# Kernel optimization log

Hardware: AMD Instinct MI355X
Metric: run time of the kernel (lower is better)

## Reference

```python
"""Hybrid decoder trunk: 2 layers of an interleaved + parallel hybrid.

Even layers: one combined input projection feeds two parallel head groups,
  (A) a causal multi-scale pooling mixer (PoolFormer style, windows 2/4/8/16) and
  (B) multi-head latent attention (DeepSeek-V3 style: low-rank q / kv latents,
      decoupled shared rotary key), whose outputs are concatenated into one
      output projection.
Odd layers: a Griffin / Hawk recurrent block (combined projection -> GeLU gate branch
  and x branch -> width-4 causal depthwise conv -> RG-LRU scan), one output projection.
Every layer then cross-attends (4 heads) into 256 memory tokens and applies a dense
SwiGLU FFN. Pre-RMSNorm before every sub-layer, plain residual adds, final RMSNorm.

Inputs:  x (BATCH, SEQ, D_MODEL) f32, mem (BATCH, 256, D_MODEL) f32,
         positions (BATCH, SEQ) int32, plus all weights.
Output:  (BATCH, SEQ, D_MODEL).
"""
import jax, jax.numpy as jnp
from jax import lax

D_MODEL = 1024
BATCH = 2
SEQ = 16384
DEPTH = 2

N_EVEN = (DEPTH + 1) // 2
N_ODD = DEPTH // 2

POOL_DIM = D_MODEL // 2
POOL_WINDOWS = (2, 4, 8, 16)
N_POOL_GROUPS = len(POOL_WINDOWS)
POOL_GROUP_DIM = POOL_DIM // N_POOL_GROUPS

MLA_HEADS = 8
QK_NOPE_DIM = 64
QK_ROPE_DIM = 32
QK_DIM = QK_NOPE_DIM + QK_ROPE_DIM
V_HEAD_DIM = 64
Q_LORA_RANK = 256
KV_LORA_RANK = 128
ROPE_BASE = 10000.0
Q_BLOCK = 128

EVEN_IN_DIM = POOL_DIM + Q_LORA_RANK + KV_LORA_RANK + QK_ROPE_DIM
EVEN_MIX_DIM = POOL_DIM + MLA_HEADS * V_HEAD_DIM

LRU_WIDTH = D_MODEL
LRU_HEADS = 4
LRU_HEAD_DIM = LRU_WIDTH // LRU_HEADS
CONV_WIDTH = 4
LRU_C = 8.0

MEM_TOKENS = 256
MEM_HEADS = 4
MEM_HEAD_DIM = D_MODEL // MEM_HEADS

D_FF = -(-8 * D_MODEL // (3 * 256)) * 256

RMS_EPS = 1e-6
NEG_INF = -1e30


def rms_norm(x, g):
    xf = x.astype(jnp.float32)
    y = xf * lax.rsqrt(jnp.mean(xf * xf, axis=-1, keepdims=True) + RMS_EPS)
    return (y * g).astype(x.dtype)


def rope_tables(positions):
    inv_freq = ROPE_BASE ** (-jnp.arange(0, QK_ROPE_DIM, 2, dtype=jnp.float32) / QK_ROPE_DIM)
    ang = positions.astype(jnp.float32)[..., None] * inv_freq
    return jnp.cos(ang), jnp.sin(ang)


def apply_rope(t, cos, sin):
    t1, t2 = jnp.split(t.astype(jnp.float32), 2, axis=-1)
    out = jnp.concatenate([t1 * cos - t2 * sin, t2 * cos + t1 * sin], axis=-1)
    return out.astype(t.dtype)


def pool_mixer(u, pool_w, pool_scale):
    B, S, _ = u.shape
    ug = u.reshape(B, S, N_POOL_GROUPS, POOL_GROUP_DIM)
    uf = ug.astype(jnp.float32)
    csum = jnp.concatenate([jnp.zeros((B, 1, N_POOL_GROUPS, POOL_GROUP_DIM), jnp.float32),
                            jnp.cumsum(uf, axis=1)], axis=1)
    t = jnp.arange(S)
    means = []
    for g, w in enumerate(POOL_WINDOWS):
        lo = jnp.maximum(t + 1 - w, 0)
        win_sum = csum[:, 1:, g] - csum[:, lo, g]
        cnt = jnp.minimum(t + 1, w).astype(jnp.float32)
        means.append(win_sum / cnt[None, :, None])
    pooled = (jnp.stack(means, axis=2) - uf).astype(u.dtype)
    y = jnp.einsum('bsgc,gcd->bsgd', pooled, pool_w).reshape(B, S, POOL_DIM)
    return y * pool_scale.astype(y.dtype)


def mla_causal_attention(q_nope, q_rope, k_nope, k_rope, v):
    B, S, H, _ = q_nope.shape
    nb = S // Q_BLOCK
    qn = q_nope.reshape(B, nb, Q_BLOCK, H, QK_NOPE_DIM).transpose(1, 0, 2, 3, 4)
    qr = q_rope.reshape(B, nb, Q_BLOCK, H, QK_ROPE_DIM).transpose(1, 0, 2, 3, 4)
    starts = jnp.arange(nb, dtype=jnp.int32) * Q_BLOCK
    kpos = jnp.arange(S, dtype=jnp.int32)
    scale = QK_DIM ** -0.5

    def one_block(args):
        qn_b, qr_b, start = args
        s = (jnp.einsum('bqhd,bkhd->bhqk', qn_b, k_nope).astype(jnp.float32)
             + jnp.einsum('bqhr,bkr->bhqk', qr_b, k_rope).astype(jnp.float32)) * scale
        qpos = start + jnp.arange(Q_BLOCK, dtype=jnp.int32)
        mask = kpos[None, :] <= qpos[:, None]
        s = jnp.where(mask[None, None], s, NEG_INF)
        p = jax.nn.softmax(s, axis=-1).astype(v.dtype)
        return jnp.einsum('bhqk,bkhd->bqhd', p, v)

    out = lax.map(one_block, (qn, qr, starts))
    return out.transpose(1, 0, 2, 3, 4).reshape(B, S, H * V_HEAD_DIM)


def even_mixer(h, cos, sin, w_in, pool_w, pool_scale, q_norm, w_q_up, kv_norm, w_kv_up, w_out):
    B, S, _ = h.shape
    z = h @ w_in
    u, cq, ckv, kr = jnp.split(z, [POOL_DIM, POOL_DIM + Q_LORA_RANK,
                                   POOL_DIM + Q_LORA_RANK + KV_LORA_RANK], axis=-1)
    y_pool = pool_mixer(u, pool_w, pool_scale)
    q = (rms_norm(cq, q_norm) @ w_q_up).reshape(B, S, MLA_HEADS, QK_DIM)
    q_nope, q_rope = jnp.split(q, [QK_NOPE_DIM], axis=-1)
    kv = (rms_norm(ckv, kv_norm) @ w_kv_up).reshape(B, S, MLA_HEADS, QK_NOPE_DIM + V_HEAD_DIM)
    k_nope, v = jnp.split(kv, [QK_NOPE_DIM], axis=-1)
    q_rope = apply_rope(q_rope, cos[:, :, None, :], sin[:, :, None, :])
    k_rope = apply_rope(kr, cos, sin)
    y_att = mla_causal_attention(q_nope, q_rope, k_nope, k_rope, v)
    return jnp.concatenate([y_pool, y_att], axis=-1) @ w_out


def causal_depthwise_conv(xb, conv_w, conv_b):
    y = lax.conv_general_dilated(xb, conv_w[:, None, :].astype(xb.dtype), window_strides=(1,),
                                 padding=((CONV_WIDTH - 1, 0),),
                                 dimension_numbers=('NWC', 'WIO', 'NWC'),
                                 feature_group_count=xb.shape[-1])
    return y + conv_b.astype(y.dtype)


def linear_scan_combine(c1, c2):
    a1, b1 = c1
    a2, b2 = c2
    return a1 * a2, a2 * b1 + b2


def odd_mixer(h, reset, w_in, conv_w, conv_b, w_rgate, b_rgate, w_igate, b_igate, lam, w_out):
    B, S, _ = h.shape
    z = h @ w_in
    gate_branch, xb = jnp.split(z, [LRU_WIDTH], axis=-1)
    xb = causal_depthwise_conv(xb, conv_w, conv_b)
    xg = xb.reshape(B, S, LRU_HEADS, LRU_HEAD_DIM)
    r = jax.nn.sigmoid(jnp.einsum('bshc,hcd->bshd', xg, w_rgate).reshape(B, S, LRU_WIDTH) + b_rgate)
    i = jax.nn.sigmoid(jnp.einsum('bshc,hcd->bshd', xg, w_igate).reshape(B, S, LRU_WIDTH) + b_igate)
    log_a = -LRU_C * r.astype(jnp.float32) * jax.nn.softplus(-lam.astype(jnp.float32))
    a = jnp.exp(log_a)
    mult = jnp.sqrt(jnp.maximum(-jnp.expm1(2.0 * log_a), 0.0))
    a = jnp.where(reset, 0.0, a)
    mult = jnp.where(reset, 1.0, mult)
    b = mult * (i * xb).astype(jnp.float32)
    _, hseq = lax.associative_scan(linear_scan_combine, (a, b), axis=1)
    y = jax.nn.gelu(gate_branch) * hseq.astype(h.dtype)
    return y @ w_out


def mem_cross_attention(h, mem, norm_mem, w_q, w_kv, w_o):
    B, S, _ = h.shape
    m = rms_norm(mem, norm_mem)
    q = (h @ w_q).reshape(B, S, MEM_HEADS, MEM_HEAD_DIM)
    k, v = jnp.split(m @ w_kv, 2, axis=-1)
    k = k.reshape(B, -1, MEM_HEADS, MEM_HEAD_DIM)
    v = v.reshape(B, -1, MEM_HEADS, MEM_HEAD_DIM)
    s = jnp.einsum('bqhd,bkhd->bhqk', q, k).astype(jnp.float32) * (MEM_HEAD_DIM ** -0.5)
    p = jax.nn.softmax(s, axis=-1).astype(v.dtype)
    o = jnp.einsum('bhqk,bkhd->bqhd', p, v).reshape(B, S, D_MODEL)
    return o @ w_o


def swiglu(h, w_gate_up, w_down):
    g, u = jnp.split(h @ w_gate_up, 2, axis=-1)
    return (jax.nn.silu(g) * u) @ w_down


def setup_inputs(seed: int = 0) -> dict:
    key = jax.random.key(seed)
    ks = iter(jax.random.split(key, 48))
    f32 = jnp.float32

    def w(shape, fan_in):
        return jax.random.normal(next(ks), shape, f32) * fan_in ** -0.5

    def gain(shape):
        return 1.0 + 0.02 * jax.random.normal(next(ks), shape, f32)

    def bias(shape):
        return 0.02 * jax.random.normal(next(ks), shape, f32)

    E, O, L = N_EVEN, N_ODD, DEPTH
    x = jax.random.normal(next(ks), (BATCH, SEQ, D_MODEL), f32)
    mem = jax.random.normal(next(ks), (BATCH, MEM_TOKENS, D_MODEL), f32)
    positions = jnp.broadcast_to(jnp.arange(SEQ, dtype=jnp.int32), (BATCH, SEQ))
    a_c = jax.random.uniform(next(ks), (O, LRU_WIDTH), f32, 0.9, 0.999)
    s_l = a_c ** (1.0 / LRU_C)
    lam = jnp.log(s_l) - jnp.log1p(-s_l)
    return {
        "x": x,
        "mem": mem,
        "positions": positions,
        "ev_norm": gain((E, D_MODEL)),
        "ev_w_in": w((E, D_MODEL, EVEN_IN_DIM), D_MODEL),
        "ev_pool_w": w((E, N_POOL_GROUPS, POOL_GROUP_DIM, POOL_GROUP_DIM), POOL_GROUP_DIM),
        "ev_pool_scale": gain((E, POOL_DIM)),
        "ev_q_norm": gain((E, Q_LORA_RANK)),
        "ev_w_q_up": w((E, Q_LORA_RANK, MLA_HEADS * QK_DIM), Q_LORA_RANK),
        "ev_kv_norm": gain((E, KV_LORA_RANK)),
        "ev_w_kv_up": w((E, KV_LORA_RANK, MLA_HEADS * (QK_NOPE_DIM + V_HEAD_DIM)), KV_LORA_RANK),
        "ev_w_out": w((E, EVEN_MIX_DIM, D_MODEL), EVEN_MIX_DIM),
        "od_norm": gain((O, D_MODEL)),
        "od_w_in": w((O, D_MODEL, 2 * LRU_WIDTH), D_MODEL),
        "od_conv_w": w((O, CONV_WIDTH, LRU_WIDTH), CONV_WIDTH),
        "od_conv_b": bias((O, LRU_WIDTH)),
        "od_w_rgate": w((O, LRU_HEADS, LRU_HEAD_DIM, LRU_HEAD_DIM), LRU_HEAD_DIM),
        "od_b_rgate": bias((O, LRU_WIDTH)),
        "od_w_igate": w((O, LRU_HEADS, LRU_HEAD_DIM, LRU_HEAD_DIM), LRU_HEAD_DIM),
        "od_b_igate": bias((O, LRU_WIDTH)),
        "od_lambda": lam,
        "od_w_out": w((O, LRU_WIDTH, D_MODEL), LRU_WIDTH),
        "xa_norm_x": gain((L, D_MODEL)),
        "xa_norm_mem": gain((L, D_MODEL)),
        "xa_w_q": w((L, D_MODEL, D_MODEL), D_MODEL),
        "xa_w_kv": w((L, D_MODEL, 2 * D_MODEL), D_MODEL),
        "xa_w_o": w((L, D_MODEL, D_MODEL), D_MODEL),
        "ffn_norm": gain((L, D_MODEL)),
        "ffn_w_gate_up": w((L, D_MODEL, 2 * D_FF), D_MODEL),
        "ffn_w_down": w((L, D_FF, D_MODEL), D_FF),
        "final_norm": gain((D_MODEL,)),
    }


def reference(x, mem, positions,
              ev_norm, ev_w_in, ev_pool_w, ev_pool_scale, ev_q_norm, ev_w_q_up,
              ev_kv_norm, ev_w_kv_up, ev_w_out,
              od_norm, od_w_in, od_conv_w, od_conv_b, od_w_rgate, od_b_rgate,
              od_w_igate, od_b_igate, od_lambda, od_w_out,
              xa_norm_x, xa_norm_mem, xa_w_q, xa_w_kv, xa_w_o,
              ffn_norm, ffn_w_gate_up, ffn_w_down, final_norm):
    cos, sin = rope_tables(positions)
    reset = (positions == 0)[..., None]
    for layer in range(DEPTH):
        j = layer // 2
        if layer % 2 == 0:
            h = rms_norm(x, ev_norm[j])
            x = x + even_mixer(h, cos, sin, ev_w_in[j], ev_pool_w[j], ev_pool_scale[j],
                               ev_q_norm[j], ev_w_q_up[j], ev_kv_norm[j], ev_w_kv_up[j],
                               ev_w_out[j])
        else:
            h = rms_norm(x, od_norm[j])
            x = x + odd_mixer(h, reset, od_w_in[j], od_conv_w[j], od_conv_b[j],
                              od_w_rgate[j], od_b_rgate[j], od_w_igate[j], od_b_igate[j],
                              od_lambda[j], od_w_out[j])
        x = x + mem_cross_attention(rms_norm(x, xa_norm_x[layer]), mem, xa_norm_mem[layer],
                                    xa_w_q[layer], xa_w_kv[layer], xa_w_o[layer])
        x = x + swiglu(rms_norm(x, ffn_norm[layer]), ffn_w_gate_up[layer], ffn_w_down[layer])
    return rms_norm(x, final_norm)
```

## Files before the change

### kernel.hip

```cpp
#include <hip/hip_runtime.h>
#include <hip/hip_cooperative_groups.h>
#include <cstdio>
#include <cstdint>
namespace cg = cooperative_groups;

#define LAS __attribute__((address_space(3)))
typedef unsigned short bf16;
typedef short bf16x8 __attribute__((ext_vector_type(8)));
typedef short s16x4 __attribute__((ext_vector_type(4)));
typedef float f32x4 __attribute__((ext_vector_type(4)));
typedef float f32x2 __attribute__((ext_vector_type(2)));
typedef float f32x16 __attribute__((ext_vector_type(16)));
typedef unsigned u32x4 __attribute__((ext_vector_type(4)));
typedef unsigned u32x2 __attribute__((ext_vector_type(2)));

constexpr int SEQ = 16384, BATCH = 2, M = BATCH * SEQ, D = 1024;
constexpr int DFF = 2816;
constexpr float RMS_EPS = 1e-6f;
constexpr float LOG2E = 1.4426950408889634f;
constexpr int NTHREADS = 512, NWAVES = 8;
constexpr int RING_BYTES = 131072, LDS_BYTES = 147456, EPI_OFF = RING_BYTES;

typedef __bf16 bf16x2_t __attribute__((ext_vector_type(2)));
__device__ __forceinline__ unsigned pk2(float lo, float hi) { f32x2 v = {lo, hi}; bf16x2_t b = __builtin_convertvector(v, bf16x2_t); return __builtin_bit_cast(unsigned, b); }
__device__ __forceinline__ float bflo(unsigned w) { return __uint_as_float(w << 16); }
__device__ __forceinline__ float bfhi(unsigned w) { return __uint_as_float(w & 0xffff0000u); }
__device__ __forceinline__ float ex2(float x) { return __builtin_amdgcn_exp2f(x); }
__device__ __forceinline__ float rcp(float x) { return __builtin_amdgcn_rcpf(x); }
__device__ __forceinline__ float sigmoidf_(float x) { return rcp(1.0f + ex2(-x * LOG2E)); }
__device__ __forceinline__ float gelu_tanh(float x) { const float u = 0.7978845608028654f * (x + 0.044715f * x * x * x); return x * sigmoidf_(2.0f * u); }
__device__ __forceinline__ float wave_sum(float v) {
#pragma unroll
    for (int o = 1; o < 64; o <<= 1) v += __shfl_xor(v, o);
    return v;
}
#define LDS_WAIT() asm volatile("s_waitcnt lgkmcnt(0)" ::: "memory")

namespace pg8 {
constexpr int BM = 256, BK = 64, HALF = 128, HTB = HALF * BK * 2, NXCD = 8, WGM = 4;
__host__ __device__ __forceinline__ int lds_byte(int r, int c) { const int st = (r >> 4) * 2 + (c >> 5), rr = r & 15, cc = c & 31, ob = rr * 64 + cc * 2; return st * 1024 + (ob ^ (((ob >> 9) & 1) << 5)); }
__host__ __device__ __forceinline__ void stage_rc(int b, int& R, int& C) { const int st = b / 1024, sb = b % 1024, swz = sb ^ (((sb >> 9) & 1) << 5); R = (st >> 1) * 16 + swz / 64; C = (st & 1) * 32 + (swz % 64) / 2; }
struct Unit { int pm, pn; };
struct Gemm { const bf16* A; const bf16* Bt; int Mr, N, K, lda, ldb; long a_pm_off, a_pn_off; int a_pn_shift; long b_pn_off; int b_pm_div; long b_pm_off; };
__device__ __forceinline__ Gemm mk(const bf16* A, const bf16* Bt, int Mr, int N, int K) {
    Gemm g; g.A = A; g.Bt = Bt; g.Mr = Mr; g.N = N; g.K = K; g.lda = K; g.ldb = K; g.a_pm_off = 256L * K; g.a_pn_off = 0; g.a_pn_shift = 0; g.b_pn_off = 256L * K; g.b_pm_div = 1 << 30; g.b_pm_off = 0; return g; }
struct StaticOrder {
    int nM, nN, nwg, G, c;
    __device__ void init(int Mr, int N, int G_, int c_) { nM = Mr / BM; nN = N / BM; nwg = nM * nN; G = G_; c = c_; }
    __device__ bool next(int i, Unit& u) const {
        const long L = (long)i * G + c; if (L >= nwg) return false;
        int wgid = (int)L; { const int q = nwg / NXCD, r = nwg % NXCD, xcd = wgid % NXCD, off = wgid / NXCD; wgid = (xcd < r ? xcd * (q + 1) : r * (q + 1) + (xcd - r) * q) + off; }
        const int nig = WGM * nN, gid = wgid / nig, fm = gid * WGM, gsz = (nM - fm) < WGM ? (nM - fm) : WGM;
        u.pm = fm + ((wgid % nig) % gsz); u.pn = (wgid % nig) / gsz; return true;
    }
};

enum { E_PLAIN = 0, E_EVIN, E_QROPE, E_POOL, E_RES, E_SOFTMAX, E_SWIGLU, E_ODIN, E_GATE, E_VT };
struct Epi {
    int mode;
    bf16* O; int ldc; float scale;
    bf16 *O2, *O3, *O4;
    const float* base; float* out;
    const float *cosT, *sinT;
    const float *vec0, *vec1, *vec2;
    const int* pos;
    const bf16* xb; float* aout;
};
__device__ __forceinline__ void st8(bf16* p, f32x4 v0, f32x4 v1) { u32x4 w; w.x = pk2(v0[0], v0[1]); w.y = pk2(v0[2], v0[3]); w.z = pk2(v1[0], v1[1]); w.w = pk2(v1[2], v1[3]); *(u32x4*)p = w; }
__device__ __forceinline__ void st4(bf16* p, f32x4 v) { u32x2 w; w.x = pk2(v[0], v[1]); w.y = pk2(v[2], v[3]); *(u32x2*)p = w; }

__device__ __forceinline__ void run_epi(const Epi& E, f32x4 (&acc)[2][2][4][2], const Unit& u, int wr, int wc, int fr, int fq, LAS unsigned char* lds) {
    const int rowb = u.pm * BM + wr * 64 + fr, colb = u.pn * BM + wc * 32 + 4 * fq;
    const int colp = u.pn * BM + wc * 32 + 8 * fq;
    switch (E.mode) {
    case E_PLAIN: {
#pragma unroll
        for (int ai = 0; ai < 2; ++ai)
#pragma unroll
            for (int m = 0; m < 4; ++m) { const size_t row = (size_t)(rowb + ai * HALF + m * 16); bf16* rp = E.O + row * E.ldc + colp;
                float sc = E.scale; if (E.vec0) sc *= rsqrtf(E.vec0[row] * (1.f / D) + RMS_EPS);
#pragma unroll
                for (int bj = 0; bj < 2; ++bj) st8(rp + bj * HALF, acc[ai][bj][m][0] * sc, acc[ai][bj][m][1] * sc); }
    } break;
    case E_EVIN: {
        const int pn = u.pn;
#pragma unroll
        for (int ai = 0; ai < 2; ++ai)
#pragma unroll
            for (int m = 0; m < 4; ++m) { const size_t row = (size_t)(rowb + ai * HALF + m * 16);
                if (pn < 2) { bf16* rp = E.O + row * 512 + colb;
#pragma unroll
                    for (int bj = 0; bj < 2; ++bj)
#pragma unroll
                        for (int n = 0; n < 2; ++n) st4(rp + bj * HALF + n * 16, acc[ai][bj][m][n]);
                } else if (pn == 2) { bf16* rp = E.O2 + row * 256 + (colb - 512);
#pragma unroll
                    for (int bj = 0; bj < 2; ++bj)
#pragma unroll
                        for (int n = 0; n < 2; ++n) st4(rp + bj * HALF + n * 16, acc[ai][bj][m][n]);
                } else { bf16* rp = E.O3 + row * 128 + (colb - 768);
#pragma unroll
                    for (int n = 0; n < 2; ++n) st4(rp + n * 16, acc[ai][0][m][n]);
                    if (wc == 0) { const f32x4 c = *(const f32x4*)(E.cosT + row * 16 + 4 * fq), s = *(const f32x4*)(E.sinT + row * 16 + 4 * fq);
                        const f32x4 v0 = acc[ai][1][m][0], v1 = acc[ai][1][m][1];
                        st4(E.O4 + row * 32 + 4 * fq, v0 * c - v1 * s); st4(E.O4 + row * 32 + 16 + 4 * fq, v1 * c + v0 * s); }
                } }
    } break;
    case E_QROPE: {
#pragma unroll
        for (int bj = 0; bj < 2; ++bj) { const int cb = u.pn * BM + bj * HALF + wc * 32; const bool rope = (cb % 96) == 64;
#pragma unroll
            for (int ai = 0; ai < 2; ++ai)
#pragma unroll
                for (int m = 0; m < 4; ++m) { const size_t row = (size_t)(rowb + ai * HALF + m * 16); bf16* rp = E.O + row * 768 + cb + 4 * fq;
                    f32x4 v0 = acc[ai][bj][m][0] * E.scale, v1 = acc[ai][bj][m][1] * E.scale;
                    if (rope) { const f32x4 c = *(const f32x4*)(E.cosT + row * 16 + 4 * fq), s = *(const f32x4*)(E.sinT + row * 16 + 4 * fq);
                        const f32x4 o0 = v0 * c - v1 * s, o1 = v1 * c + v0 * s; v0 = o0; v1 = o1; }
                    st4(rp, v0); st4(rp + 16, v1); } }
    } break;
    case E_POOL: {
#pragma unroll
        for (int bj = 0; bj < 2; ++bj) { const int col = colp + bj * HALF; const f32x4 s0 = *(const f32x4*)(E.vec0 + col), s1 = *(const f32x4*)(E.vec0 + col + 4);
#pragma unroll
            for (int ai = 0; ai < 2; ++ai)
#pragma unroll
                for (int m = 0; m < 4; ++m) st8(E.O + (size_t)(rowb + ai * HALF + m * 16) * E.ldc + col, acc[ai][bj][m][0] * s0, acc[ai][bj][m][1] * s1); }
    } break;
    case E_RES: {
        f32x4 bs[2][2][2][2];
#define RES_LOAD(ch) do { _Pragma("unroll") for (int g_ = 0; g_ < 2; ++g_) { const int ai_ = (ch) >> 1, m_ = 2 * ((ch) & 1) + g_; const size_t off_ = (size_t)(rowb + ai_ * HALF + m_ * 16) * D + colp; \
            _Pragma("unroll") for (int bj = 0; bj < 2; ++bj) _Pragma("unroll") for (int n = 0; n < 2; ++n) bs[(ch) & 1][g_][bj][n] = *(const f32x4*)(E.base + off_ + bj * HALF + n * 4); } } while (0)
        RES_LOAD(0);
#pragma unroll
        for (int ch = 0; ch < 4; ++ch) {
            if (ch < 3) RES_LOAD(ch + 1);
#pragma unroll
            for (int g_ = 0; g_ < 2; ++g_) { const int ai = ch >> 1, m = 2 * (ch & 1) + g_; const size_t row = (size_t)(rowb + ai * HALF + m * 16); const size_t off = row * D + colp; float q = 0.f;
#pragma unroll
                for (int bj = 0; bj < 2; ++bj) { const f32x4 o0 = bs[ch & 1][g_][bj][0] + acc[ai][bj][m][0], o1 = bs[ch & 1][g_][bj][1] + acc[ai][bj][m][1];
                    *(f32x4*)(E.out + off + bj * HALF) = o0; *(f32x4*)(E.out + off + bj * HALF + 4) = o1;
                    if (E.O) st8(E.O + off + bj * HALF, o0, o1);
                    q += (o0[0] * o0[0] + o0[1] * o0[1]) + (o0[2] * o0[2] + o0[3] * o0[3]) + (o1[0] * o1[0] + o1[1] * o1[1]) + (o1[2] * o1[2] + o1[3] * o1[3]); }
                q += __shfl_xor(q, 16); q += __shfl_xor(q, 32);
                if (fq == 0) atomicAdd(E.aout + row, q); }
            asm volatile("" ::: "memory"); }
#undef RES_LOAD
    } break;
    case E_SOFTMAX: {
        LAS float* RM = (LAS float*)(lds + EPI_OFF);
        LAS float* RS = (LAS float*)(lds + EPI_OFF + 4096);
#pragma unroll
        for (int ai = 0; ai < 2; ++ai)
#pragma unroll
            for (int m = 0; m < 4; ++m) { float mx = -3.0e38f;
                float sc = E.scale; if (E.vec0) sc *= rsqrtf(E.vec0[(size_t)(rowb + ai * HALF + m * 16)] * (1.f / D) + RMS_EPS);
#pragma unroll
                for (int bj = 0; bj < 2; ++bj)
#pragma unroll
                    for (int n = 0; n < 2; ++n) { const f32x4 x = acc[ai][bj][m][n] * sc; acc[ai][bj][m][n] = x; mx = fmaxf(mx, fmaxf(fmaxf(x[0], x[1]), fmaxf(x[2], x[3]))); }
                mx = fmaxf(mx, __shfl_xor(mx, 16)); mx = fmaxf(mx, __shfl_xor(mx, 32));
                if (fq == 0) RM[(ai * HALF + wr * 64 + m * 16 + fr) * 4 + wc] = mx; }
        LDS_WAIT(); __builtin_amdgcn_s_barrier(); asm volatile("" ::: "memory");
#pragma unroll
        for (int ai = 0; ai < 2; ++ai)
#pragma unroll
            for (int m = 0; m < 4; ++m) { const int rl = ai * HALF + wr * 64 + m * 16 + fr; const f32x4 mm = *(LAS f32x4*)(RM + rl * 4);
                const float mx = fmaxf(fmaxf(mm[0], mm[1]), fmaxf(mm[2], mm[3])); float s = 0.f;
#pragma unroll
                for (int bj = 0; bj < 2; ++bj)
#pragma unroll
                    for (int n = 0; n < 2; ++n) { f32x4 x = acc[ai][bj][m][n]; x[0] = ex2(x[0] - mx); x[1] = ex2(x[1] - mx); x[2] = ex2(x[2] - mx); x[3] = ex2(x[3] - mx); acc[ai][bj][m][n] = x; s += (x[0] + x[1]) + (x[2] + x[3]); }
                s += __shfl_xor(s, 16); s += __shfl_xor(s, 32);
                if (fq == 0) RS[rl * 4 + wc] = s; }
        LDS_WAIT(); __builtin_amdgcn_s_barrier(); asm volatile("" ::: "memory");
#pragma unroll
        for (int ai = 0; ai < 2; ++ai)
#pragma unroll
            for (int m = 0; m < 4; ++m) { const int rl = ai * HALF + wr * 64 + m * 16 + fr; const f32x4 ss = *(LAS f32x4*)(RS + rl * 4);
                const float inv = rcp((ss[0] + ss[1]) + (ss[2] + ss[3])); bf16* rp = E.O + (size_t)(u.pm * BM + rl) * E.ldc + colp;
#pragma unroll
                for (int bj = 0; bj < 2; ++bj) st8(rp + bj * HALF, acc[ai][bj][m][0] * inv, acc[ai][bj][m][1] * inv); }
    } break;
    case E_SWIGLU: {
        const int colh = u.pn * HALF + wc * 32 + 8 * fq;
#pragma unroll
        for (int ai = 0; ai < 2; ++ai)
#pragma unroll
            for (int m = 0; m < 4; ++m) { const size_t row = (size_t)(rowb + ai * HALF + m * 16); const float rs = rsqrtf(E.vec0[row] * (1.f / D) + RMS_EPS); f32x4 o[2];
#pragma unroll
                for (int n = 0; n < 2; ++n) { const f32x4 g = acc[ai][0][m][n] * rs, uu = acc[ai][1][m][n] * rs;
#pragma unroll
                    for (int e = 0; e < 4; ++e) o[n][e] = g[e] * sigmoidf_(g[e]) * uu[e]; }
                st8(E.O + row * DFF + colh, o[0], o[1]); }
    } break;
    case E_ODIN: {
        const bool isg = u.pn < 4;
#pragma unroll
        for (int ai = 0; ai < 2; ++ai)
#pragma unroll
            for (int m = 0; m < 4; ++m) { const size_t row = (size_t)(rowb + ai * HALF + m * 16); const float rs = rsqrtf(E.vec0[row] * (1.f / D) + RMS_EPS);
                bf16* rp = (isg ? E.O + row * D + colp : E.O2 + row * D + (colp - D));
#pragma unroll
                for (int bj = 0; bj < 2; ++bj) { f32x4 v0 = acc[ai][bj][m][0] * rs, v1 = acc[ai][bj][m][1] * rs;
                    if (isg) {
#pragma unroll
                        for (int e = 0; e < 4; ++e) { v0[e] = gelu_tanh(v0[e]); v1[e] = gelu_tanh(v1[e]); } }
                    st8(rp + bj * HALF, v0, v1); } }
    } break;
    case E_GATE: {
        const int c = (u.pn >> 1) * 256 + (u.pn & 1) * HALF + wc * 32 + 8 * fq;
        f32x4 br[2], bi[2], sp[2];
#pragma unroll
        for (int n = 0; n < 2; ++n) { br[n] = *(const f32x4*)(E.vec0 + c + 4 * n); bi[n] = *(const f32x4*)(E.vec1 + c + 4 * n); sp[n] = *(const f32x4*)(E.vec2 + c + 4 * n); }
#pragma unroll
        for (int ai = 0; ai < 2; ++ai) {
            u32x4 xws[4]; int pss[4];
#pragma unroll
            for (int m = 0; m < 4; ++m) { const size_t row = (size_t)(rowb + ai * HALF + m * 16); xws[m] = *(const u32x4*)(E.xb + row * D + c); pss[m] = E.pos[row]; }
#pragma unroll
            for (int m = 0; m < 4; ++m) { const size_t row = (size_t)(rowb + ai * HALF + m * 16); const bool rst = pss[m] == 0;
                const u32x4 xw = xws[m]; const float xv[8] = {bflo(xw.x), bfhi(xw.x), bflo(xw.y), bfhi(xw.y), bflo(xw.z), bfhi(xw.z), bflo(xw.w), bfhi(xw.w)};
                f32x4 av[2], bv[2];
#pragma unroll
                for (int n = 0; n < 2; ++n) { const f32x4 pr = acc[ai][0][m][n] + br[n], pi = acc[ai][1][m][n] + bi[n];
#pragma unroll
                    for (int e = 0; e < 4; ++e) { const float r = sigmoidf_(pr[e]), ig = sigmoidf_(pi[e]); const float la = -sp[n][e] * r; float a = ex2(la * LOG2E);
                        const float x2 = 2.0f * la; const float om = (x2 > -0.01f) ? -(x2 + x2 * x2 * (0.5f + x2 * (1.0f / 6.0f))) : 1.0f - ex2(x2 * LOG2E);
                        float mult = sqrtf(fmaxf(om, 0.f)); if (rst) { a = 0.f; mult = 1.f; }
                        av[n][e] = a; bv[n][e] = mult * (ig * xv[4 * n + e]); } }
                *(f32x4*)(E.aout + row * D + c) = av[0]; *(f32x4*)(E.aout + row * D + c + 4) = av[1]; st8(E.O + row * D + c, bv[0], bv[1]); }
            asm volatile("" ::: "memory"); }
    } break;
    case E_VT: {
#pragma unroll
        for (int ai = 0; ai < 2; ++ai)
#pragma unroll
            for (int m = 0; m < 4; ++m) { const size_t row = (size_t)(rowb + ai * HALF + m * 16);
#pragma unroll
                for (int bj = 0; bj < 2; ++bj) { const int col = colp + bj * HALF, b16 = col & ~15, hf = (col >> 3) & 1; bf16* rp = E.O + row * E.ldc + b16 + 4 * hf;
                    st4(rp, acc[ai][bj][m][0]); st4(rp + 8, acc[ai][bj][m][1]); } }
    } break;
    default: break;
    }
}

__device__ __forceinline__ void gemm_phase(LAS unsigned char* lds, const Gemm g, const StaticOrder& S, const Epi& E, const int tid) {
    const int wid = __builtin_amdgcn_readfirstlane(tid >> 6), lane = tid & 63, wr = wid >> 2, wc = wid & 3, fr = lane & 15, fq = lane >> 4;
    const int K = g.K, nt = K / BK;
    unsigned voffA, voffB;
    { int R, C; stage_rc(tid * 16, R, C); const bool perm = (E.mode != E_EVIN) && (E.mode != E_QROPE);
      const int rho = R & 31, Rb = perm ? ((R & ~31) + 8 * ((rho & 15) >> 2) + 4 * (rho >> 4) + (rho & 3)) : R;
      voffA = (unsigned)(R * g.lda + C) * 2u; voffB = (unsigned)(Rb * g.ldb + C) * 2u; }
    const size_t q64A = (size_t)64 * g.lda * 2, q64B = (size_t)64 * g.ldb * 2;
    const size_t kstep = (size_t)(BK * 2);
    const size_t hstepA = (size_t)HALF * g.lda * 2, hstepB = (size_t)HALF * g.ldb * 2;
    const unsigned ldsw = (unsigned)wid * 1024u;
    const int aoff = lds_byte(wr * 64 + fr, fq * 8), boff = lds_byte(wc * 32 + fr, fq * 8);
#define PG8_ABASE(u) ((const char*)g.A + ((size_t)(u).pm * g.a_pm_off + (size_t)((u).pn >> g.a_pn_shift) * g.a_pn_off) * 2)
#define PG8_BBASE(u) ((const char*)g.Bt + ((size_t)(u).pn * g.b_pn_off + (size_t)((u).pm / g.b_pm_div) * g.b_pm_off) * 2)
#define PG8_SA(b, h) (((b) * 2 + (h)) * HTB)
#define PG8_SB(b, h) ((4 + (b) * 2 + (h)) * HTB)
#define PG8_Q64(v) PG8_Q64_##v
#define PG8_Q64_voffA q64A
#define PG8_Q64_voffB q64B
#define PG8_STAGE(bufoff, gbase, voff) do { \
        __builtin_amdgcn_global_load_lds((const unsigned*)((const char*)(gbase) + (voff)), (LAS unsigned*)(lds + (bufoff) + ldsw), 16, 0, 0); \
        __builtin_amdgcn_global_load_lds((const unsigned*)((const char*)(gbase) + PG8_Q64(voff) + (voff)), (LAS unsigned*)(lds + (bufoff) + ldsw + 8192), 16, 0, 0); } while (0)
#define PG8_LDA(dst, b, h) do { _Pragma("unroll") for (int m = 0; m < 4; ++m) _Pragma("unroll") for (int k = 0; k < 2; ++k) dst[m][k] = *(const LAS bf16x8*)(lds + PG8_SA(b, h) + aoff + m * 2048 + k * 1024); } while (0)
#define PG8_LDB(dst, b, h) do { _Pragma("unroll") for (int n = 0; n < 2; ++n) _Pragma("unroll") for (int k = 0; k < 2; ++k) dst[n][k] = *(const LAS bf16x8*)(lds + PG8_SB(b, h) + boff + n * 2048 + k * 1024); } while (0)
#define PG8_MMA(ai, bj, At, Bt) do { __builtin_amdgcn_s_setprio(1); _Pragma("unroll") for (int m = 0; m < 4; ++m) _Pragma("unroll") for (int n = 0; n < 2; ++n) _Pragma("unroll") for (int k = 0; k < 2; ++k) \
        acc[ai][bj][m][n] = __builtin_amdgcn_mfma_f32_16x16x32_bf16(Bt[n][k], At[m][k], acc[ai][bj][m][n], 0, 0, 0); __builtin_amdgcn_s_setprio(0); } while (0)
#define PG8_WAIT_V(n) asm volatile("s_waitcnt vmcnt(" #n ")" ::: "memory")
#define PG8_WAIT_L(n) asm volatile("s_waitcnt lgkmcnt(" #n ")" ::: "memory")
#define PG8_BAR __builtin_amdgcn_s_barrier()
#define PG8_SCHED __builtin_amdgcn_sched_barrier(0)
    Unit cur, nxt; int ui = 0;
    if (!S.next(0, cur)) return;
    f32x4 acc[2][2][4][2];
#pragma unroll
    for (int a = 0; a < 2; ++a)
#pragma unroll
        for (int b = 0; b < 2; ++b)
#pragma unroll
            for (int m = 0; m < 4; ++m)
#pragma unroll
                for (int n = 0; n < 2; ++n) acc[a][b][m][n] = (f32x4){0.f, 0.f, 0.f, 0.f};
    bf16x8 At[4][2], B0[2][2], B1[2][2];
    const char* cA = PG8_ABASE(cur); const char* cB = PG8_BBASE(cur);
    PG8_STAGE(PG8_SB(0, 0), cB, voffB); PG8_STAGE(PG8_SB(0, 1), cB + hstepB, voffB); PG8_STAGE(PG8_SA(0, 0), cA, voffA); PG8_STAGE(PG8_SA(0, 1), cA + hstepA, voffA);
    if (wr == 1) PG8_BAR;
    PG8_WAIT_V(2); PG8_BAR;
    PG8_STAGE(PG8_SB(1, 0), cB + kstep, voffB); PG8_STAGE(PG8_SA(1, 0), cA + kstep, voffA); PG8_STAGE(PG8_SB(1, 1), cB + hstepB + kstep, voffB);
    PG8_WAIT_V(6); PG8_BAR;
    for (;;) {
        const bool has_next = S.next(ui + 1, nxt);
        const char* nA = has_next ? PG8_ABASE(nxt) : cA; const char* nB = has_next ? PG8_BBASE(nxt) : cB;
        for (int t = 0; t < nt; t += 2) {
            const bool last = (t == nt - 2);
            const char* a1 = cA + (size_t)(t + 1) * kstep;
            const char* a2 = last ? nA : cA + (size_t)(t + 2) * kstep; const char* b2 = last ? nB : cB + (size_t)(t + 2) * kstep;
            const char* a3 = a2 + kstep; const char* b3 = b2 + kstep;
            PG8_LDB(B0, 0, 0); PG8_LDB(B1, 0, 1); PG8_SCHED; PG8_LDA(At, 0, 0); PG8_STAGE(PG8_SA(1, 1), a1 + hstepA, voffA);
            PG8_WAIT_V(8); PG8_WAIT_L(0); PG8_BAR; PG8_MMA(0, 0, At, B0); PG8_MMA(0, 1, At, B1); PG8_BAR; PG8_SCHED;
            PG8_LDA(At, 0, 1); PG8_STAGE(PG8_SB(0, 0), b2, voffB); PG8_STAGE(PG8_SB(0, 1), b2 + hstepB, voffB); PG8_STAGE(PG8_SA(0, 0), a2, voffA);
            PG8_WAIT_V(8); PG8_WAIT_L(0); PG8_BAR; PG8_MMA(1, 0, At, B0); PG8_MMA(1, 1, At, B1); PG8_BAR; PG8_SCHED;
            PG8_LDB(B0, 1, 0); PG8_LDB(B1, 1, 1); PG8_SCHED; PG8_LDA(At, 1, 0); PG8_STAGE(PG8_SA(0, 1), a2 + hstepA, voffA);
            PG8_WAIT_V(8); PG8_WAIT_L(0); PG8_BAR; PG8_MMA(0, 0, At, B0); PG8_MMA(0, 1, At, B1); PG8_BAR; PG8_SCHED;
            PG8_LDA(At, 1, 1); PG8_STAGE(PG8_SB(1, 0), b3, voffB); PG8_STAGE(PG8_SB(1, 1), b3 + hstepB, voffB); PG8_STAGE(PG8_SA(1, 0), a3, voffA);
            PG8_WAIT_V(8); PG8_WAIT_L(0); PG8_BAR; PG8_MMA(1, 0, At, B0); PG8_MMA(1, 1, At, B1); PG8_BAR; PG8_SCHED;
        }
        if (wr == 0) PG8_BAR;
        run_epi(E, acc, cur, wr, wc, fr, fq, lds);
        if (!has_next) break;
#pragma unroll
        for (int a = 0; a < 2; ++a)
#pragma unroll
            for (int b = 0; b < 2; ++b)
#pragma unroll
                for (int m = 0; m < 4; ++m)
#pragma unroll
                    for (int n = 0; n < 2; ++n) acc[a][b][m][n] = (f32x4){0.f, 0.f, 0.f, 0.f};
        cur = nxt; cA = nA; cB = nB; ++ui;
        if (wr == 1) PG8_BAR;
    }
    PG8_WAIT_V(0);
    PG8_BAR;
#undef PG8_ABASE
#undef PG8_BBASE
#undef PG8_SA
#undef PG8_SB
#undef PG8_STAGE
#undef PG8_Q64
#undef PG8_Q64_voffA
// ... 409 lines not shown
            PHASE_BEGIN
            {
                const bf16* XBP = WSP(bf16, WS_XBP); bf16* XB = XN;
                const int half = gw & 1; const int c0 = half * 512 + 8 * lane;
                float wv[4][8], bias[8];
#pragma unroll
                for (int j = 0; j < 4; ++j)
#pragma unroll
                    for (int e = 0; e < 8; ++e) wv[j][e] = a.od_conv_w[j * 1024 + c0 + e];
#pragma unroll
                for (int e = 0; e < 8; ++e) bias[e] = a.od_conv_b[c0 + e];
                const int NW2 = NGW >> 1, RPW = (M + NW2 - 1) / NW2, r0 = (gw >> 1) * RPW, r1 = (r0 + RPW < M) ? r0 + RPW : M;
                float h1[8], h2[8], h3[8];
#pragma unroll
                for (int e = 0; e < 8; ++e) { h1[e] = 0.f; h2[e] = 0.f; h3[e] = 0.f; }
                if (r0 < M) { const int s0 = r0 & (SEQ - 1);
                    if (s0 >= 1) { const u32x4 v = *(const u32x4*)(XBP + (size_t)(r0 - 1) * D + c0); h1[0] = bflo(v.x); h1[1] = bfhi(v.x); h1[2] = bflo(v.y); h1[3] = bfhi(v.y); h1[4] = bflo(v.z); h1[5] = bfhi(v.z); h1[6] = bflo(v.w); h1[7] = bfhi(v.w); }
                    if (s0 >= 2) { const u32x4 v = *(const u32x4*)(XBP + (size_t)(r0 - 2) * D + c0); h2[0] = bflo(v.x); h2[1] = bfhi(v.x); h2[2] = bflo(v.y); h2[3] = bfhi(v.y); h2[4] = bflo(v.z); h2[5] = bfhi(v.z); h2[6] = bflo(v.w); h2[7] = bfhi(v.w); }
                    if (s0 >= 3) { const u32x4 v = *(const u32x4*)(XBP + (size_t)(r0 - 3) * D + c0); h3[0] = bflo(v.x); h3[1] = bfhi(v.x); h3[2] = bflo(v.y); h3[3] = bfhi(v.y); h3[4] = bflo(v.z); h3[5] = bfhi(v.z); h3[6] = bflo(v.w); h3[7] = bfhi(v.w); } }
                for (int rb = r0; rb < r1; rb += 8) {
                    u32x4 vv[8];
#pragma unroll
                    for (int q = 0; q < 8; ++q) { const int row = (rb + q < r1) ? rb + q : r1 - 1; vv[q] = *(const u32x4*)(XBP + (size_t)row * D + c0); }
#pragma unroll
                    for (int q = 0; q < 8; ++q) { const int row = rb + q;
                        if (row < r1) {
                            if ((row & (SEQ - 1)) == 0) {
#pragma unroll
                                for (int e = 0; e < 8; ++e) { h1[e] = 0.f; h2[e] = 0.f; h3[e] = 0.f; } }
                            const float cur[8] = {bflo(vv[q].x), bfhi(vv[q].x), bflo(vv[q].y), bfhi(vv[q].y), bflo(vv[q].z), bfhi(vv[q].z), bflo(vv[q].w), bfhi(vv[q].w)};
                            float acc[8];
#pragma unroll
                            for (int e = 0; e < 8; ++e) { acc[e] = bias[e] + wv[0][e] * h3[e] + wv[1][e] * h2[e] + wv[2][e] * h1[e] + wv[3][e] * cur[e]; h3[e] = h2[e]; h2[e] = h1[e]; h1[e] = cur[e]; }
                            u32x4 o; o.x = pk2(acc[0], acc[1]); o.y = pk2(acc[2], acc[3]); o.z = pk2(acc[4], acc[5]); o.w = pk2(acc[6], acc[7]);
                            *(u32x4*)(XB + (size_t)row * D + c0) = o; } }
                }
            }
            PHASE_END
            PHASE_BEGIN
            { Gemm g = pg8::mk(XN, WSP(bf16, W_GATE), M, 2048, 256); g.lda = 1024; g.a_pm_off = 256L * 1024; g.a_pn_off = 256; g.a_pn_shift = 1; StaticOrder S; S.init(M, 2048, G, bx);
              Epi E{}; E.mode = pg8::E_GATE; E.O = WSP(bf16, WS_B); E.aout = WSP(float, WS_A); E.vec0 = a.od_b_rgate; E.vec1 = a.od_b_igate; E.vec2 = WSP(float, WS_SP8); E.pos = a.pos; E.xb = XN;
              pg8::gemm_phase(lds, g, S, E, fresh_tid(wave)); }
            PHASE_END
            PHASE_BEGIN
            {
                const float* A_ = WSP(float, WS_A); const bf16* B_ = WSP(bf16, WS_B);
                const int grp = tid >> 7, c = 8 * (tid & 127);
                LAS float* X = (LAS float*)lds;
                for (int it = vcu; it < 256; it += G) { const size_t r0 = (size_t)it * 128 + 32 * grp;
                    float A[8], B[8];
#pragma unroll
                    for (int e = 0; e < 8; ++e) { A[e] = 1.f; B[e] = 0.f; }
#pragma unroll 8
                    for (int t = 0; t < 32; ++t) { const f32x4 a0 = *(const f32x4*)(A_ + (r0 + t) * D + c), a1 = *(const f32x4*)(A_ + (r0 + t) * D + c + 4); const u32x4 bw = *(const u32x4*)(B_ + (r0 + t) * D + c);
                        const float av[8] = {a0[0], a0[1], a0[2], a0[3], a1[0], a1[1], a1[2], a1[3]}; const float bv[8] = {bflo(bw.x), bfhi(bw.x), bflo(bw.y), bfhi(bw.y), bflo(bw.z), bfhi(bw.z), bflo(bw.w), bfhi(bw.w)};
#pragma unroll
                        for (int e = 0; e < 8; ++e) { B[e] = av[e] * B[e] + bv[e]; A[e] *= av[e]; } }
                    float* sa = WSP(float, WS_SA) + ((size_t)it * 4 + grp) * D + c; float* sb = WSP(float, WS_SB) + ((size_t)it * 4 + grp) * D + c;
                    *(f32x4*)sa = (f32x4){A[0], A[1], A[2], A[3]}; *(f32x4*)(sa + 4) = (f32x4){A[4], A[5], A[6], A[7]};
                    *(f32x4*)sb = (f32x4){B[0], B[1], B[2], B[3]}; *(f32x4*)(sb + 4) = (f32x4){B[4], B[5], B[6], B[7]};
                    LAS float* xp = X + (grp * 128 + (tid & 127)) * 16;
#pragma unroll
                    for (int e = 0; e < 8; ++e) { xp[e] = A[e]; xp[8 + e] = B[e]; }
                    __syncthreads();
                    if (grp == 0) { float CA_[8], CB_[8];
#pragma unroll
                        for (int e = 0; e < 8; ++e) { CA_[e] = A[e]; CB_[e] = B[e]; }
#pragma unroll
                        for (int g2 = 1; g2 < 4; ++g2) { const LAS float* yp = X + (g2 * 128 + tid) * 16;
#pragma unroll
                            for (int e = 0; e < 8; ++e) { const float a2 = yp[e], b2 = yp[8 + e]; CB_[e] = a2 * CB_[e] + b2; CA_[e] *= a2; } }
                        float* ca = WSP(float, WS_CA) + (size_t)it * D + c; float* cb = WSP(float, WS_CB) + (size_t)it * D + c;
                        *(f32x4*)ca = (f32x4){CA_[0], CA_[1], CA_[2], CA_[3]}; *(f32x4*)(ca + 4) = (f32x4){CA_[4], CA_[5], CA_[6], CA_[7]};
                        *(f32x4*)cb = (f32x4){CB_[0], CB_[1], CB_[2], CB_[3]}; *(f32x4*)(cb + 4) = (f32x4){CB_[4], CB_[5], CB_[6], CB_[7]}; }
                    __syncthreads(); }
            }
            PHASE_END
            PHASE_BEGIN
            {
                const float* A_ = WSP(float, WS_A); const bf16* B_ = WSP(bf16, WS_B); const bf16* GB = WSP(bf16, WS_GB);
                const int grp = tid >> 7, c = 8 * (tid & 127);
                for (int it = vcu; it < 256; it += G) { const size_t r0 = (size_t)it * 128 + 32 * grp; const int j = it & 127, it0 = it - j;
                    float h[8];
#pragma unroll
                    for (int e = 0; e < 8; ++e) h[e] = 0.f;
#pragma unroll 4
                    for (int jj = 0; jj < j; ++jj) { const float* ca = WSP(float, WS_CA) + (size_t)(it0 + jj) * D + c; const float* cb = WSP(float, WS_CB) + (size_t)(it0 + jj) * D + c;
                        const f32x4 a0 = *(const f32x4*)ca, a1 = *(const f32x4*)(ca + 4), b0 = *(const f32x4*)cb, b1 = *(const f32x4*)(cb + 4);
#pragma unroll
                        for (int e = 0; e < 4; ++e) { h[e] = a0[e] * h[e] + b0[e]; h[4 + e] = a1[e] * h[4 + e] + b1[e]; } }
                    for (int g2 = 0; g2 < grp; ++g2) { const float* sa = WSP(float, WS_SA) + ((size_t)it * 4 + g2) * D + c; const float* sb = WSP(float, WS_SB) + ((size_t)it * 4 + g2) * D + c;
                        const f32x4 a0 = *(const f32x4*)sa, a1 = *(const f32x4*)(sa + 4), b0 = *(const f32x4*)sb, b1 = *(const f32x4*)(sb + 4);
#pragma unroll
                        for (int e = 0; e < 4; ++e) { h[e] = a0[e] * h[e] + b0[e]; h[4 + e] = a1[e] * h[4 + e] + b1[e]; } }
#pragma unroll 8
                    for (int t = 0; t < 32; ++t) { const f32x4 a0 = *(const f32x4*)(A_ + (r0 + t) * D + c), a1 = *(const f32x4*)(A_ + (r0 + t) * D + c + 4); const u32x4 bw = *(const u32x4*)(B_ + (r0 + t) * D + c), gv = *(const u32x4*)(GB + (r0 + t) * D + c);
                        const float av[8] = {a0[0], a0[1], a0[2], a0[3], a1[0], a1[1], a1[2], a1[3]}; const float bv[8] = {bflo(bw.x), bfhi(bw.x), bflo(bw.y), bfhi(bw.y), bflo(bw.z), bfhi(bw.z), bflo(bw.w), bfhi(bw.w)};
                        const float gg[8] = {bflo(gv.x), bfhi(gv.x), bflo(gv.y), bfhi(gv.y), bflo(gv.z), bfhi(gv.z), bflo(gv.w), bfhi(gv.w)};
#pragma unroll
                        for (int e = 0; e < 8; ++e) h[e] = av[e] * h[e] + bv[e];
                        u32x4 o; o.x = pk2(gg[0] * h[0], gg[1] * h[1]); o.y = pk2(gg[2] * h[2], gg[3] * h[3]); o.z = pk2(gg[4] * h[4], gg[5] * h[5]); o.w = pk2(gg[6] * h[6], gg[7] * h[7]);
                        *(u32x4*)(MIX + (r0 + t) * D + c) = o; }
                }
            }
            PHASE_END
            PHASE_BEGIN
            { Gemm g = pg8::mk(MIX, WSP(bf16, W_ODOUT), M, 1024, 1024); StaticOrder S; S.init(M, 1024, G, bx);
              Epi E{}; E.mode = pg8::E_RES; E.base = outp; E.out = outp; E.O = XN; E.aout = WSP(float, WS_SSQ) + 3 * (size_t)M; pg8::gemm_phase(lds, g, S, E, fresh_tid(wave)); }
            PHASE_END
        }
        PHASE_BEGIN
        { Gemm g = pg8::mk(XN, WSP(bf16, WS_WQK) + (size_t)l * 2 * 1024 * 1024, M, 1024, 1024); g.b_pm_div = 64; g.b_pm_off = 1024L * 1024; StaticOrder S; S.init(M, 1024, G, bx);
          Epi E{}; E.mode = pg8::E_SOFTMAX; E.O = WSP(bf16, WS_P); E.ldc = 1024; E.scale = 0.0625f * LOG2E; E.vec0 = WSP(float, WS_SSQ) + (size_t)(3 * l) * M; pg8::gemm_phase(lds, g, S, E, fresh_tid(wave)); }
        PHASE_END
        PHASE_BEGIN
        { Gemm g = pg8::mk(WSP(bf16, WS_P), WSP(bf16, WS_WPP) + (size_t)l * 2 * 1024 * 1024, M, 1024, 1024); g.b_pm_div = 64; g.b_pm_off = 1024L * 1024; StaticOrder S; S.init(M, 1024, G, bx);
          Epi E{}; E.mode = pg8::E_RES; E.base = outp; E.out = outp; E.O = XN; E.aout = WSP(float, WS_SSQ) + (size_t)(3 * l + 1) * M; pg8::gemm_phase(lds, g, S, E, fresh_tid(wave)); }
        PHASE_END
        PHASE_BEGIN
        { Gemm g = pg8::mk(XN, WSP(bf16, W_FFN1 + l * 11 * MiB), M, 2 * DFF, 1024); StaticOrder S; S.init(M, 2 * DFF, G, bx);
          Epi E{}; E.mode = pg8::E_SWIGLU; E.O = WSP(bf16, WS_H); E.vec0 = WSP(float, WS_SSQ) + (size_t)(3 * l + 1) * M; pg8::gemm_phase(lds, g, S, E, fresh_tid(wave)); }
        PHASE_END
        PHASE_BEGIN
        { Gemm g = pg8::mk(WSP(bf16, WS_H), WSP(bf16, W_FFN2) + (size_t)l * (1024 * DFF), M, 1024, DFF); StaticOrder S; S.init(M, 1024, G, bx);
          Epi E{}; E.mode = pg8::E_RES; E.base = outp; E.out = outp; E.O = (l == 0) ? XN : nullptr; E.aout = WSP(float, WS_SSQ) + (size_t)(l == 0 ? 2 : 5) * M; pg8::gemm_phase(lds, g, S, E, fresh_tid(wave)); }
        PHASE_END
    }

    PHASE_BEGIN
    {
        const f32x4* gr = (const f32x4*)a.final_norm + lane; const float* ssq = WSP(float, WS_SSQ) + 5 * (size_t)M;
        f32x4 gg[4];
#pragma unroll
        for (int j = 0; j < 4; ++j) gg[j] = gr[64 * j];
        int m = gw;
        for (; m + 3 * NGW < M; m += 4 * NGW) {
            f32x4 v[4][4]; float rs[4];
#pragma unroll
            for (int q = 0; q < 4; ++q) { const f32x4* xr = (const f32x4*)(outp + (size_t)(m + q * NGW) * D) + lane; rs[q] = ssq[m + q * NGW];
#pragma unroll
                for (int j = 0; j < 4; ++j) v[q][j] = xr[64 * j]; }
#pragma unroll
            for (int q = 0; q < 4; ++q) { f32x4* xr = (f32x4*)(outp + (size_t)(m + q * NGW) * D) + lane; const float rstd = rsqrtf(rs[q] * (1.f / D) + RMS_EPS);
#pragma unroll
                for (int j = 0; j < 4; ++j) xr[64 * j] = v[q][j] * rstd * gg[j]; }
        }
        for (; m < M; m += NGW) { f32x4* xr = (f32x4*)(outp + (size_t)m * D) + lane; const float rstd = rsqrtf(ssq[m] * (1.f / D) + RMS_EPS);
#pragma unroll
            for (int j = 0; j < 4; ++j) xr[64 * j] = xr[64 * j] * rstd * gg[j]; }
    }
    PHASE_END
    }
}
#undef a
constexpr int N_PHASES = 6 + 6 + 8 + 1;

#ifndef MK_N_LAUNCHES
#define MK_N_LAUNCHES 1
#endif
extern "C" void kernel_launch(void* const* d_in, const int* in_sizes, int n_in, void* d_out, int out_size, void* d_ws, size_t ws_size, hipStream_t stream) {
    static int grid = 0;
    if (grid == 0) {
        if (n_in != 31 || ws_size < WS_NEED) { fprintf(stderr, "kernel_launch: unexpected n_in %d or ws_size %zu\n", n_in, ws_size); grid = -1; return; }
        int dev = 0, cus = 0, per_cu = 0;
        hipGetDevice(&dev); hipDeviceGetAttribute(&cus, hipDeviceAttributeMultiprocessorCount, dev);
        if (hipFuncSetAttribute((const void*)hybrid_fwd, hipFuncAttributeMaxDynamicSharedMemorySize, LDS_BYTES) != hipSuccess) { fprintf(stderr, "kernel_launch: hipFuncSetAttribute failed\n"); grid = -1; return; }
        hipOccupancyMaxActiveBlocksPerMultiprocessor(&per_cu, (const void*)hybrid_fwd, NTHREADS, LDS_BYTES);
        (void)hipGetLastError();
        if (per_cu < 1) per_cu = 1;
        grid = cus * 1;
        if (grid > 256) grid = 256;
    }
    if (grid < 0) return;
// ... 18 lines not shown
```

Baseline: 3.310 ms.

## Split RG-LRU carry prefix across thread groups and vectorize RoPE epilogue stores

In the RG-LRU scan's final phase, each 128-thread group used to walk the whole chunk-carry prefix serially. Now each of the four groups composes one quarter of the prefix into an affine (A, B) pair, and the pairs are combined through LDS with two barriers. This cuts the serial dependency chain and the redundant global reads per block. Separately, the EVIN and QROPE epilogues now use the permuted B layout, so each lane stores 8 contiguous bf16 values, and the rotary partner values are fetched with cross-lane shuffles instead of being held in the same lane.

```diff
diff --git a/kernel.hip b/kernel.hip
--- a/kernel.hip
+++ b/kernel.hip
@@ -83,40 +83,40 @@
                 for (int bj = 0; bj < 2; ++bj) st8(rp + bj * HALF, acc[ai][bj][m][0] * sc, acc[ai][bj][m][1] * sc); }
     } break;
     case E_EVIN: {
-        const int pn = u.pn;
+        const int pn = u.pn; const float sgn = (fq < 2) ? -1.f : 1.f; const int ci = 8 * (fq & 1);
 #pragma unroll
         for (int ai = 0; ai < 2; ++ai)
 #pragma unroll
             for (int m = 0; m < 4; ++m) { const size_t row = (size_t)(rowb + ai * HALF + m * 16);
-                if (pn < 2) { bf16* rp = E.O + row * 512 + colb;
-#pragma unroll
-                    for (int bj = 0; bj < 2; ++bj)
-#pragma unroll
-                        for (int n = 0; n < 2; ++n) st4(rp + bj * HALF + n * 16, acc[ai][bj][m][n]);
-                } else if (pn == 2) { bf16* rp = E.O2 + row * 256 + (colb - 512);
-#pragma unroll
-                    for (int bj = 0; bj < 2; ++bj)
-#pragma unroll
-                        for (int n = 0; n < 2; ++n) st4(rp + bj * HALF + n * 16, acc[ai][bj][m][n]);
-                } else { bf16* rp = E.O3 + row * 128 + (colb - 768);
-#pragma unroll
-                    for (int n = 0; n < 2; ++n) st4(rp + n * 16, acc[ai][0][m][n]);
-                    if (wc == 0) { const f32x4 c = *(const f32x4*)(E.cosT + row * 16 + 4 * fq), s = *(const f32x4*)(E.sinT + row * 16 + 4 * fq);
-                        const f32x4 v0 = acc[ai][1][m][0], v1 = acc[ai][1][m][1];
-                        st4(E.O4 + row * 32 + 4 * fq, v0 * c - v1 * s); st4(E.O4 + row * 32 + 16 + 4 * fq, v1 * c + v0 * s); }
+                if (pn < 2) { bf16* rp = E.O + row * 512 + colp;
+#pragma unroll
+                    for (int bj = 0; bj < 2; ++bj) st8(rp + bj * HALF, acc[ai][bj][m][0], acc[ai][bj][m][1]);
+                } else if (pn == 2) { bf16* rp = E.O2 + row * 256 + (colp - 512);
+#pragma unroll
+                    for (int bj = 0; bj < 2; ++bj) st8(rp + bj * HALF, acc[ai][bj][m][0], acc[ai][bj][m][1]);
+                } else { st8(E.O3 + row * 128 + (colp - 768), acc[ai][0][m][0], acc[ai][0][m][1]);
+                    if (wc == 0) { const f32x4 v0 = acc[ai][1][m][0], v1 = acc[ai][1][m][1]; f32x4 p0, p1;
+#pragma unroll
+                        for (int e = 0; e < 4; ++e) { p0[e] = __shfl_xor(v0[e], 32); p1[e] = __shfl_xor(v1[e], 32); }
+                        const f32x4 c0 = *(const f32x4*)(E.cosT + row * 16 + ci), c1 = *(const f32x4*)(E.cosT + row * 16 + ci + 4), s0 = *(const f32x4*)(E.sinT + row * 16 + ci), s1 = *(const f32x4*)(E.sinT + row * 16 + ci + 4);
+                        st8(E.O4 + row * 32 + 8 * fq, v0 * c0 + p0 * s0 * sgn, v1 * c1 + p1 * s1 * sgn); }
                 } }
     } break;
     case E_QROPE: {
+        const float sgn = (fq < 2) ? -1.f : 1.f; const int ci = 8 * (fq & 1);
 #pragma unroll
         for (int bj = 0; bj < 2; ++bj) { const int cb = u.pn * BM + bj * HALF + wc * 32; const bool rope = (cb % 96) == 64;
 #pragma unroll
             for (int ai = 0; ai < 2; ++ai)
 #pragma unroll
-                for (int m = 0; m < 4; ++m) { const size_t row = (size_t)(rowb + ai * HALF + m * 16); bf16* rp = E.O + row * 768 + cb + 4 * fq;
+                for (int m = 0; m < 4; ++m) { const size_t row = (size_t)(rowb + ai * HALF + m * 16); bf16* rp = E.O + row * 768 + cb + 8 * fq;
                     f32x4 v0 = acc[ai][bj][m][0] * E.scale, v1 = acc[ai][bj][m][1] * E.scale;
-                    if (rope) { const f32x4 c = *(const f32x4*)(E.cosT + row * 16 + 4 * fq), s = *(const f32x4*)(E.sinT + row * 16 + 4 * fq);
-                        const f32x4 o0 = v0 * c - v1 * s, o1 = v1 * c + v0 * s; v0 = o0; v1 = o1; }
-                    st4(rp, v0); st4(rp + 16, v1); } }
+                    if (rope) { f32x4 p0, p1;
+#pragma unroll
+                        for (int e = 0; e < 4; ++e) { p0[e] = __shfl_xor(v0[e], 32); p1[e] = __shfl_xor(v1[e], 32); }
+                        const f32x4 c0 = *(const f32x4*)(E.cosT + row * 16 + ci), c1 = *(const f32x4*)(E.cosT + row * 16 + ci + 4), s0 = *(const f32x4*)(E.sinT + row * 16 + ci), s1 = *(const f32x4*)(E.sinT + row * 16 + ci + 4);
+                        v0 = v0 * c0 + p0 * s0 * sgn; v1 = v1 * c1 + p1 * s1 * sgn; }
+                    st8(rp, v0, v1); } }
     } break;
     case E_POOL: {
 #pragma unroll
@@ -248,7 +248,7 @@
     const int wid = __builtin_amdgcn_readfirstlane(tid >> 6), lane = tid & 63, wr = wid >> 2, wc = wid & 3, fr = lane & 15, fq = lane >> 4;
     const int K = g.K, nt = K / BK;
     unsigned voffA, voffB;
-    { int R, C; stage_rc(tid * 16, R, C); const bool perm = (E.mode != E_EVIN) && (E.mode != E_QROPE);
+    { int R, C; stage_rc(tid * 16, R, C); const bool perm = true;
       const int rho = R & 31, Rb = perm ? ((R & ~31) + 8 * ((rho & 15) >> 2) + 4 * (rho >> 4) + (rho & 3)) : R;
       voffA = (unsigned)(R * g.lda + C) * 2u; voffB = (unsigned)(Rb * g.ldb + C) * 2u; }
     const size_t q64A = (size_t)64 * g.lda * 2, q64B = (size_t)64 * g.ldb * 2;
@@ -824,13 +824,26 @@
                 const int grp = tid >> 7, c = 8 * (tid & 127);
                 for (int it = vcu; it < 256; it += G) { const size_t r0 = (size_t)it * 128 + 32 * grp; const int j = it & 127, it0 = it - j;
                     float h[8];
-#pragma unroll
-                    for (int e = 0; e < 8; ++e) h[e] = 0.f;
+                    { float PA[8], PB[8];
+#pragma unroll
+                      for (int e = 0; e < 8; ++e) { PA[e] = 1.f; PB[e] = 0.f; }
+                      const int q0 = (j * grp) >> 2, q1 = (j * (grp + 1)) >> 2;
 #pragma unroll 4
-                    for (int jj = 0; jj < j; ++jj) { const float* ca = WSP(float, WS_CA) + (size_t)(it0 + jj) * D + c; const float* cb = WSP(float, WS_CB) + (size_t)(it0 + jj) * D + c;
-                        const f32x4 a0 = *(const f32x4*)ca, a1 = *(const f32x4*)(ca + 4), b0 = *(const f32x4*)cb, b1 = *(const f32x4*)(cb + 4);
-#pragma unroll
-                        for (int e = 0; e < 4; ++e) { h[e] = a0[e] * h[e] + b0[e]; h[4 + e] = a1[e] * h[4 + e] + b1[e]; } }
+                      for (int jj = q0; jj < q1; ++jj) { const float* ca = WSP(float, WS_CA) + (size_t)(it0 + jj) * D + c; const float* cb = WSP(float, WS_CB) + (size_t)(it0 + jj) * D + c;
+                          const f32x4 a0 = *(const f32x4*)ca, a1 = *(const f32x4*)(ca + 4), b0 = *(const f32x4*)cb, b1 = *(const f32x4*)(cb + 4);
+#pragma unroll
+                          for (int e = 0; e < 4; ++e) { PB[e] = a0[e] * PB[e] + b0[e]; PA[e] *= a0[e]; PB[4 + e] = a1[e] * PB[4 + e] + b1[e]; PA[4 + e] *= a1[e]; } }
+                      LAS float* X = (LAS float*)lds; LAS float* xp = X + (grp * 128 + (tid & 127)) * 16;
+#pragma unroll
+                      for (int e = 0; e < 8; ++e) { xp[e] = PA[e]; xp[8 + e] = PB[e]; }
+                      __syncthreads();
+#pragma unroll
+                      for (int e = 0; e < 8; ++e) h[e] = 0.f;
+#pragma unroll
+                      for (int g2 = 0; g2 < 4; ++g2) { const LAS float* yp = X + (g2 * 128 + (tid & 127)) * 16;
+#pragma unroll
+                          for (int e = 0; e < 8; ++e) h[e] = yp[e] * h[e] + yp[8 + e]; }
+                      __syncthreads(); }
                     for (int g2 = 0; g2 < grp; ++g2) { const float* sa = WSP(float, WS_SA) + ((size_t)it * 4 + g2) * D + c; const float* sb = WSP(float, WS_SB) + ((size_t)it * 4 + g2) * D + c;
                         const f32x4 a0 = *(const f32x4*)sa, a1 = *(const f32x4*)(sa + 4), b0 = *(const f32x4*)sb, b1 = *(const f32x4*)(sb + 4);
 #pragma unroll
```

Measured after the change: 3.286 ms (median of 2 runs). Within noise of the previous version (-0.7%).
